# Optimization experiments

Measured on AMD Instinct MI355X. Metric: run time of the kernel, lower is better.

## Reference

```python
"""One inference step of a 2-layer hybrid streaming encoder (YOCO-style dual path).

Layer pattern (DEPTH even): first N_A = DEPTH//2 layers use chunk-causal multi-scale
retention (RetNet, chunkwise recurrent), the remaining N_B layers use forgetting
attention (FoX) reading ONE shared K/V + log-forget set projected from the residual
stream after the last retention layer (including its channel mixer). Every layer is
macaron: h += 1/2 SwiGLU(RMSNorm h); h += mixer(RMSNorm h); h += 1/2 SwiGLU(RMSNorm h).
One final RMSNorm.

Inputs:
  x_prompt   (BATCH, SEQ, D_MODEL)        first SEQ frames of BATCH new streams
  x_sample   (DEC_BATCH, DEC_SEQ, D_MODEL) next frames of DEC_BATCH running streams
  state_ret  (N_A, DEC_BATCH, RET_HEADS, RET_DK, RET_DV) retention state per A layer
  cache_k    (DEC_BATCH, PAST_LEN, FOX_HEADS, FOX_DH)  shared FoX keys
  cache_v    (DEC_BATCH, PAST_LEN, FOX_HEADS, FOX_DH)  shared FoX values
  cache_logf (DEC_BATCH, PAST_LEN, FOX_HEADS)          shared per-row log forget gate
  + weights.
Returns tuple:
  y_prompt          (BATCH, SEQ, D_MODEL)
  y_sample          (DEC_BATCH, DEC_SEQ, D_MODEL)
  state_ret_prompt  (N_A, BATCH, RET_HEADS, RET_DK, RET_DV)
  k_prompt          (BATCH, SEQ, FOX_HEADS, FOX_DH)
  v_prompt          (BATCH, SEQ, FOX_HEADS, FOX_DH)
  logf_prompt       (BATCH, SEQ, FOX_HEADS)
  state_ret_sample  (N_A, DEC_BATCH, RET_HEADS, RET_DK, RET_DV)
  k_sample          (DEC_BATCH, DEC_SEQ, FOX_HEADS, FOX_DH)
  v_sample          (DEC_BATCH, DEC_SEQ, FOX_HEADS, FOX_DH)
  logf_sample       (DEC_BATCH, DEC_SEQ, FOX_HEADS)
"""
import jax, jax.numpy as jnp
from jax import lax

D_MODEL = 1024
BATCH = 16
SEQ = 4096
DEPTH = 2
DEC_BATCH = 32
DEC_SEQ = 64
PAST_LEN = 1024

CHUNK = 64
N_A = DEPTH // 2
N_B = DEPTH - N_A
RET_HEADS = 4
RET_DK = D_MODEL // RET_HEADS
RET_DV = 2 * RET_DK
RET_V = RET_HEADS * RET_DV
FOX_HEADS = 16
FOX_DH = D_MODEL // FOX_HEADS
FOX_W = FOX_HEADS * FOX_DH
D_FF = 2816
Q_BLOCK = 128
ROPE_BASE = 10000.0
EPS = 1e-6


def rmsnorm(x, g):
    xf = x.astype(jnp.float32)
    y = xf * lax.rsqrt(jnp.mean(xf * xf, axis=-1, keepdims=True) + EPS) * g.astype(jnp.float32)
    return y.astype(x.dtype)


def swiglu_ffn(h, g, w_in, w_out):
    gate, up = jnp.split(rmsnorm(h, g) @ w_in, 2, axis=-1)
    return (jax.nn.silu(gate) * up) @ w_out


def rope(x, pos):
    half = x.shape[-1] // 2
    inv = ROPE_BASE ** (-jnp.arange(half, dtype=jnp.float32) / half)
    ang = pos.astype(jnp.float32)[:, None] * inv[None, :]
    cos, sin = jnp.cos(ang)[None, :, None, :], jnp.sin(ang)[None, :, None, :]
    xf = x.astype(jnp.float32)
    x1, x2 = xf[..., :half], xf[..., half:]
    return jnp.concatenate([x1 * cos - x2 * sin, x1 * sin + x2 * cos], axis=-1)


def retention_log_gamma():
    return jnp.log1p(-jnp.exp2(-5.0 - jnp.arange(RET_HEADS, dtype=jnp.float32)))


def retention_chunk(S, q, k, v, log_gamma):
    c = q.shape[1]
    pos = jnp.arange(c, dtype=jnp.float32)
    dist = jnp.abs(pos[:, None] - pos[None, :])
    decay_intra = jnp.exp(log_gamma[:, None, None] * dist)
    scores = jnp.einsum('bchd,bshd->bhcs', q, k) * decay_intra[None]
    intra = jnp.einsum('bhcs,bshe->bche', scores, v)
    q_decay = jnp.exp(log_gamma[None, :] * (pos[:, None] + 1.0))
    inter = jnp.einsum('bchd,bhde->bche', q, S) * q_decay[None, :, :, None]
    k_decay = jnp.exp(log_gamma[None, :] * (c - 1.0 - pos[:, None]))
    S_new = jnp.exp(log_gamma * c)[None, :, None, None] * S + jnp.einsum(
        'bchd,bche->bhde', k * k_decay[None, :, :, None], v)
    return S_new, intra + inter


def retention_mixer(h, S0, pos, chunk_len, w_in, gn_g, w_out):
    B, L, _ = h.shape
    q, k, v, g = jnp.split(h @ w_in, [D_MODEL, 2 * D_MODEL, 2 * D_MODEL + RET_V], axis=-1)
    q = rope(q.reshape(B, L, RET_HEADS, RET_DK), pos) * (RET_DK ** -0.5)
    k = rope(k.reshape(B, L, RET_HEADS, RET_DK), pos)
    v = v.reshape(B, L, RET_HEADS, RET_DV).astype(jnp.float32)
    n = L // chunk_len
    to_chunks = lambda t: jnp.moveaxis(t.reshape(B, n, chunk_len, *t.shape[2:]), 1, 0)
    log_gamma = retention_log_gamma()
    S_fin, o = lax.scan(lambda S, qkv: retention_chunk(S, qkv[0], qkv[1], qkv[2], log_gamma),
                        S0.astype(jnp.float32), (to_chunks(q), to_chunks(k), to_chunks(v)))
    o = jnp.moveaxis(o, 0, 1).reshape(B, L, RET_HEADS, RET_DV)
    mu = jnp.mean(o, axis=-1, keepdims=True)
    var = jnp.mean(jnp.square(o - mu), axis=-1, keepdims=True)
    o = ((o - mu) * lax.rsqrt(var + EPS)).reshape(B, L, RET_V) * gn_g.astype(jnp.float32)
    o = (jax.nn.silu(g.astype(jnp.float32)) * o).astype(h.dtype)
    return o @ w_out, S_fin


def fox_kv(h, kv_g, w_kvf, b_f):
    B, L, _ = h.shape
    k, v, fl = jnp.split(rmsnorm(h, kv_g) @ w_kvf, [FOX_W, 2 * FOX_W], axis=-1)
    logf = jax.nn.log_sigmoid(fl.astype(jnp.float32) + b_f.astype(jnp.float32))
    return (k.reshape(B, L, FOX_HEADS, FOX_DH), v.reshape(B, L, FOX_HEADS, FOX_DH), logf)


def fox_block(q_blk, c_blk, qpos, k, v, cumf, kpos):
    s = jnp.einsum('bqhd,bkhd->bhqk', q_blk, k).astype(jnp.float32) * (FOX_DH ** -0.5)
    s = s + jnp.swapaxes(c_blk, 1, 2)[..., None] - jnp.swapaxes(cumf, 1, 2)[:, :, None, :]
    s = jnp.where((qpos[:, None] >= kpos[None, :])[None, None], s, -jnp.inf)
    p = jax.nn.softmax(s, axis=-1)
    return jnp.einsum('bhqk,bkhd->bqhd', p.astype(v.dtype), v)


def fox_mixer(h, w_q, w_out, k, v, cumf, kpos, qpos, c_q):
    B, L, _ = h.shape
    q = (h @ w_q).reshape(B, L, FOX_HEADS, FOX_DH)
    nb = max(L // Q_BLOCK, 1)
    qb = L // nb
    blocks = (jnp.moveaxis(q.reshape(B, nb, qb, FOX_HEADS, FOX_DH), 1, 0),
              jnp.moveaxis(c_q.reshape(B, nb, qb, FOX_HEADS), 1, 0),
              qpos.reshape(nb, qb))
    o = lax.map(lambda a: fox_block(a[0], a[1], a[2], k, v, cumf, kpos), blocks)
    o = jnp.moveaxis(o, 0, 1).reshape(B, L, FOX_W)
    return o @ w_out


def trunk(x, pos, chunk_len, ret_S0, past, p):
    h = x
    L = x.shape[1]
    ret_states = []
    k_new = v_new = logf_new = None
    k_all = v_all = cumf_all = kpos = c_q = None
    for layer in range(DEPTH):
        h = h + 0.5 * swiglu_ffn(h, p['ffn1_g'][layer], p['ffn1_w_in'][layer], p['ffn1_w_out'][layer])
        hn = rmsnorm(h, p['mix_g'][layer])
        if layer < N_A:
            y, S = retention_mixer(hn, ret_S0[layer], pos, chunk_len,
                                   p['ret_w_in'][layer], p['ret_gn_g'][layer], p['ret_w_out'][layer])
            ret_states.append(S)
        else:
            j = layer - N_A
            y = fox_mixer(hn, p['fox_w_q'][j], p['fox_w_out'][j], k_all, v_all, cumf_all, kpos, pos, c_q)
        h = h + y
        h = h + 0.5 * swiglu_ffn(h, p['ffn2_g'][layer], p['ffn2_w_in'][layer], p['ffn2_w_out'][layer])
        if layer == N_A - 1:
            k_new, v_new, logf_new = fox_kv(h, p['kv_g'], p['fox_w_kvf'], p['fox_b_f'])
            if past is None:
                k_all, v_all, logf_all = k_new, v_new, logf_new
            else:
                k_all = jnp.concatenate([past[0].astype(k_new.dtype), k_new], axis=1)
                v_all = jnp.concatenate([past[1].astype(v_new.dtype), v_new], axis=1)
                logf_all = jnp.concatenate([past[2].astype(jnp.float32), logf_new], axis=1)
            cumf_all = jnp.cumsum(logf_all, axis=1)
            n_keys = k_all.shape[1]
            kpos = jnp.arange(n_keys)
            c_q = cumf_all[:, n_keys - L:]
    return (rmsnorm(h, p['final_g']), jnp.stack(ret_states), k_new, v_new, logf_new)


def setup_inputs(seed: int = 0) -> dict:
    key = jax.random.key(seed)
    ks = jax.random.split(key, 24)
    nrm = lambda k, shape, scale: jax.random.normal(k, shape, jnp.float32) * scale
    gain = lambda k, shape: 1.0 + 0.05 * jax.random.normal(k, shape, jnp.float32)
    return {
        'x_prompt': nrm(ks[0], (BATCH, SEQ, D_MODEL), 1.0),
        'x_sample': nrm(ks[1], (DEC_BATCH, DEC_SEQ, D_MODEL), 1.0),
        'state_ret': nrm(ks[2], (N_A, DEC_BATCH, RET_HEADS, RET_DK, RET_DV), 0.1),
        'cache_k': nrm(ks[3], (DEC_BATCH, PAST_LEN, FOX_HEADS, FOX_DH), 1.0),
        'cache_v': nrm(ks[4], (DEC_BATCH, PAST_LEN, FOX_HEADS, FOX_DH), 1.0),
        'cache_logf': jax.nn.log_sigmoid(3.0 + nrm(ks[5], (DEC_BATCH, PAST_LEN, FOX_HEADS), 1.0)),
        'ffn1_g': gain(ks[6], (DEPTH, D_MODEL)),
        'ffn1_w_in': nrm(ks[7], (DEPTH, D_MODEL, 2 * D_FF), D_MODEL ** -0.5),
        'ffn1_w_out': nrm(ks[8], (DEPTH, D_FF, D_MODEL), D_FF ** -0.5),
        'mix_g': gain(ks[9], (DEPTH, D_MODEL)),
        'ffn2_g': gain(ks[10], (DEPTH, D_MODEL)),
        'ffn2_w_in': nrm(ks[11], (DEPTH, D_MODEL, 2 * D_FF), D_MODEL ** -0.5),
        'ffn2_w_out': nrm(ks[12], (DEPTH, D_FF, D_MODEL), D_FF ** -0.5),
        'ret_w_in': nrm(ks[13], (N_A, D_MODEL, 2 * D_MODEL + 2 * RET_V), D_MODEL ** -0.5),
        'ret_gn_g': gain(ks[14], (N_A, RET_V)),
        'ret_w_out': nrm(ks[15], (N_A, RET_V, D_MODEL), RET_V ** -0.5),
        'kv_g': gain(ks[16], (D_MODEL,)),
        'fox_w_kvf': nrm(ks[17], (D_MODEL, 2 * FOX_W + FOX_HEADS), D_MODEL ** -0.5),
        'fox_b_f': jnp.linspace(1.0, 5.0, FOX_HEADS, dtype=jnp.float32) + nrm(ks[18], (FOX_HEADS,), 0.1),
        'fox_w_q': nrm(ks[19], (N_B, D_MODEL, FOX_W), D_MODEL ** -0.5),
        'fox_w_out': nrm(ks[20], (N_B, FOX_W, D_MODEL), FOX_W ** -0.5),
        'final_g': gain(ks[21], (D_MODEL,)),
    }


def reference(x_prompt, x_sample, state_ret, cache_k, cache_v, cache_logf,
              ffn1_g, ffn1_w_in, ffn1_w_out, mix_g, ffn2_g, ffn2_w_in, ffn2_w_out,
              ret_w_in, ret_gn_g, ret_w_out, kv_g, fox_w_kvf, fox_b_f, fox_w_q, fox_w_out, final_g):
    p = {'ffn1_g': ffn1_g, 'ffn1_w_in': ffn1_w_in, 'ffn1_w_out': ffn1_w_out, 'mix_g': mix_g,
         'ffn2_g': ffn2_g, 'ffn2_w_in': ffn2_w_in, 'ffn2_w_out': ffn2_w_out,
         'ret_w_in': ret_w_in, 'ret_gn_g': ret_gn_g, 'ret_w_out': ret_w_out,
         'kv_g': kv_g, 'fox_w_kvf': fox_w_kvf, 'fox_b_f': fox_b_f,
         'fox_w_q': fox_w_q, 'fox_w_out': fox_w_out, 'final_g': final_g}
    b_p, l_p = x_prompt.shape[0], x_prompt.shape[1]
    l_s = x_sample.shape[1]
    past_len = cache_k.shape[1]
    S0_prompt = jnp.zeros((N_A, b_p, RET_HEADS, RET_DK, RET_DV), jnp.float32)
    y_prompt, state_ret_prompt, k_prompt, v_prompt, logf_prompt = trunk(
        x_prompt, jnp.arange(l_p), CHUNK, S0_prompt, None, p)
    y_sample, state_ret_sample, k_sample, v_sample, logf_sample = trunk(
        x_sample, past_len + jnp.arange(l_s), l_s, state_ret, (cache_k, cache_v, cache_logf), p)
    return (y_prompt, y_sample, state_ret_prompt, k_prompt, v_prompt, logf_prompt,
            state_ret_sample, k_sample, v_sample, logf_sample)
```

## Files before the change

kernel.hip:

```cpp
#include <hip/hip_runtime.h>
#include <cstdio>
#include <cstdint>
namespace pg8 {
#define PG8_LAS __attribute__((address_space(3)))
typedef unsigned short bf16_t;
typedef short bf16x8 __attribute__((ext_vector_type(8)));
typedef float f32x4 __attribute__((ext_vector_type(4)));
typedef unsigned u32x4 __attribute__((ext_vector_type(4)));
constexpr int BM = 256, BK = 64, HALF = 128, HTB = HALF * BK * 2  , STAGE_BYTES = 8 * HTB, NXCD = 8, WGM = 8;

__host__ __device__ __forceinline__ int lds_byte(int r, int c) { const int st = (r >> 4) * 2 + (c >> 5), rr = r & 15, cc = c & 31, ob = rr * 64 + cc * 2; return st * 1024 + (ob ^ (((ob >> 9) & 1) << 5)); }
__host__ __device__ __forceinline__ void stage_rc(int b, int& R, int& C) { const int st = b / 1024, sb = b % 1024, swz = sb ^ (((sb >> 9) & 1) << 5); R = (st >> 1) * 16 + swz / 64; C = (st & 1) * 32 + (swz % 64) / 2; }
__host__ __device__ __forceinline__ int perm32(int rho) { const int n = rho >> 4, i = rho & 15; return 8 * (i >> 2) + 4 * n + (i & 3); }

struct Unit { int pm, pn; };
struct Gemm { const bf16_t* A; const bf16_t* Bt; int M, N, K; };

struct StaticOrder {
    int nM, nN, nwg, G, c;
    __host__ __device__ void init(int M, int N, int G_, int c_) { nM = M / BM; nN = N / BM; nwg = nM * nN; G = G_; c = c_; }
    __host__ __device__ bool next(int i, Unit& u) const {
        const long L = (long)i * G + c; if (L >= nwg) return false;
        int wgid = (int)L; { const int q = nwg / NXCD, r = nwg % NXCD, xcd = wgid % NXCD, off = wgid / NXCD; wgid = (xcd < r ? xcd * (q + 1) : r * (q + 1) + (xcd - r) * q) + off; }
        const int nig = WGM * nN, gid = wgid / nig, fm = gid * WGM, gsz = (nM - fm) < WGM ? (nM - fm) : WGM;
// ... 167 lines not shown
typedef unsigned short bf16;
typedef short bf16x8 __attribute__((ext_vector_type(8)));
typedef short s16x4 __attribute__((ext_vector_type(4)));
typedef short v4i16_t __attribute__((ext_vector_type(4)));
typedef float f32x4 __attribute__((ext_vector_type(4)));
typedef float f32x16 __attribute__((ext_vector_type(16)));
typedef unsigned u32x4 __attribute__((ext_vector_type(4)));
typedef unsigned u32x2 __attribute__((ext_vector_type(2)));
typedef float f32x2_t __attribute__((ext_vector_type(2)));
typedef __bf16 bf16x2_t __attribute__((ext_vector_type(2)));
typedef unsigned char uchar;

constexpr int NWAVES = 8, NTHR = 512;
constexpr int D = 1024, TP = 65536, TS = 2048, T = TP + TS, FF = 2816, SEQ = 4096, DSEQ = 64, PAST = 1024, KSAMP = PAST + DSEQ;
constexpr int NB_P = 16, NB_S = 32;
constexpr float EPS = 1e-6f;
constexpr float LOG2E = 1.4426950408889634f;
constexpr int LDS_BYTES = 159744;

constexpr size_t O_Y = 0, O_SRP = 69206016, O_KP = 77594624, O_VP = 144703488, O_LFP = 211812352, O_SRS = 212860928,
                 O_KS = 229638144, O_VS = 231735296, O_LFS = 233832448;
constexpr size_t SZ_WIN = (size_t)5632 * 1024 * 2, SZ_WOUT = (size_t)1024 * 2816 * 2, SZ_ACT = (size_t)T * 1024 * 2;
constexpr size_t WS_WIN = 1u << 20;
constexpr size_t WS_WOUT = WS_WIN + 4 * SZ_WIN;
constexpr size_t WS_RIN = WS_WOUT + 4 * SZ_WOUT;
constexpr size_t WS_ROUT = WS_RIN + (size_t)6144 * 1024 * 2;
constexpr size_t WS_KVF = WS_ROUT + (size_t)1024 * 2048 * 2;
constexpr size_t WS_WQ = WS_KVF + (size_t)2304 * 1024 * 2;
constexpr size_t WS_WO = WS_WQ + (size_t)1024 * 1024 * 2;
constexpr size_t WS_ROPE = WS_WO + (size_t)1024 * 1024 * 2;
constexpr size_t WS_SSQ = WS_ROPE + (size_t)4096 * 256 * 4;
constexpr size_t WS_BIASP = WS_SSQ + (size_t)T * 16 * 4;
constexpr size_t WS_BIASS = WS_BIASP + (size_t)256 * 4096 * 4;
constexpr size_t WS_HB = WS_BIASS + (size_t)512 * KSAMP * 4;
constexpr size_t WS_R = WS_HB + SZ_ACT;
constexpr size_t SZ_HID = (size_t)T * FF * 2, K2B_BYTES = (size_t)(TP + NB_S * KSAMP) * 1024 * 2;
constexpr size_t R_HID = 0, R_VO = 0, R_G = 2 * SZ_ACT, R_QF = 0, R_K2B = SZ_HID, R_V2B = R_K2B + K2B_BYTES;
constexpr size_t WS_END = WS_R + R_V2B + K2B_BYTES;
static_assert(R_G + 2 * SZ_ACT <= R_V2B + K2B_BYTES, "retention overlay");
static_assert(SZ_ACT <= SZ_HID && SZ_HID % 256 == 0, "qf overlay");
static_assert(WS_END <= (size_t)1073741824, "ws size");
static_assert(WS_HB % 256 == 0 && WS_R % 256 == 0 && WS_ROPE % 256 == 0 && WS_SSQ % 256 == 0, "align");

DI unsigned pk(float lo, float hi) { f32x2_t v = {lo, hi}; bf16x2_t b = __builtin_convertvector(v, bf16x2_t); return __builtin_bit_cast(unsigned, b); }
DI float bflo(unsigned w) { return __uint_as_float(w << 16); }
DI float bfhi(unsigned w) { return __uint_as_float(w & 0xffff0000u); }
DI float ex2(float x) { return __builtin_amdgcn_exp2f(x); }
DI float silu_f(float x) { return x * __builtin_amdgcn_rcpf(1.0f + __expf(-x)); }
DI float wave_sum(float v) {
#pragma unroll
    for (int o = 1; o < 64; o <<= 1) v += __shfl_xor(v, o);
    return v;
}
DI float row_rstd(const float* ssq, int row) {
    const f32x4* p = (const f32x4*)(ssq + (size_t)row * 16);
    const f32x4 a = p[0], b = p[1], c = p[2], d = p[3];
    const float s = (((a[0] + a[1]) + (a[2] + a[3])) + ((b[0] + b[1]) + (b[2] + b[3]))) + (((c[0] + c[1]) + (c[2] + c[3])) + ((d[0] + d[1]) + (d[2] + d[3])));
    return __builtin_amdgcn_rsqf(s * (1.0f / 1024.0f) + EPS);
}

namespace pg8 {
struct EpiSwiGLU {
    static constexpr bool PERM = true, AFTER_DRAIN = false;
    bf16_t* O; const LAS float* rl;
    __device__ __forceinline__ void operator()(const f32x4 (&acc)[2][2][4][2], const Unit& u, int wr, int wc, int fr, int fq, int ui) const {
        const int row0 = u.pm * BM + wr * 64 + fr, col0 = u.pn * 128 + wc * 32 + 8 * fq;
        const LAS float* rlu = rl + ui * 256 + wr * 64 + fr;
#pragma unroll
        for (int ai = 0; ai < 2; ++ai)
#pragma unroll
            for (int m = 0; m < 4; ++m) {
                const int row = row0 + ai * HALF + m * 16; const float rs = rlu[ai * HALF + m * 16];
                u32x4 w;
#pragma unroll
                for (int n = 0; n < 2; ++n) {
                    const f32x4 g = acc[ai][0][m][n] * rs, up = acc[ai][1][m][n] * rs;
                    const float h0 = silu_f(g[0]) * up[0], h1 = silu_f(g[1]) * up[1], h2 = silu_f(g[2]) * up[2], h3 = silu_f(g[3]) * up[3];
                    w[2 * n] = pk(h0, h1); w[2 * n + 1] = pk(h2, h3);
                }
                *(u32x4*)(O + (size_t)row * FF + col0) = w;
            }
    }
};
struct EpiRes {
    static constexpr bool PERM = true, AFTER_DRAIN = false;
    bf16_t* HB; float* ssq; float alpha;
    __device__ __forceinline__ void operator()(const f32x4 (&acc)[2][2][4][2], const Unit& u, int wr, int wc, int fr, int fq, int ui) const {
        const int row0 = u.pm * BM + wr * 64 + fr, col0 = u.pn * BM + wc * 32 + 8 * fq;
#pragma unroll
        for (int ai = 0; ai < 2; ++ai) {
            asm volatile("" ::: "memory");
            u32x4 pre[4][2];
#pragma unroll
            for (int m = 0; m < 4; ++m)
#pragma unroll
                for (int bj = 0; bj < 2; ++bj) pre[m][bj] = *(const u32x4*)(HB + (size_t)(row0 + ai * HALF + m * 16) * D + col0 + bj * HALF);
#pragma unroll
            for (int m = 0; m < 4; ++m) {
                const int row = row0 + ai * HALF + m * 16; float s = 0.f;
#pragma unroll
                for (int bj = 0; bj < 2; ++bj) {
                    const u32x4 pv = pre[m][bj];
                    const f32x4 h0 = {bflo(pv[0]), bfhi(pv[0]), bflo(pv[1]), bfhi(pv[1])}, h1 = {bflo(pv[2]), bfhi(pv[2]), bflo(pv[3]), bfhi(pv[3])};
                    const f32x4 o0 = h0 + acc[ai][bj][m][0] * alpha, o1 = h1 + acc[ai][bj][m][1] * alpha;
                    u32x4 w; w[0] = pk(o0[0], o0[1]); w[1] = pk(o0[2], o0[3]); w[2] = pk(o1[0], o1[1]); w[3] = pk(o1[2], o1[3]);
                    *(u32x4*)(HB + (size_t)row * D + col0 + bj * HALF) = w;
                    s += (o0[0] * o0[0] + o0[1] * o0[1]) + (o0[2] * o0[2] + o0[3] * o0[3]) + (o1[0] * o1[0] + o1[1] * o1[1]) + (o1[2] * o1[2] + o1[3] * o1[3]);
                }
                s += __shfl_xor(s, 16); s += __shfl_xor(s, 32);
                if (fq == 0) ssq[(size_t)row * 16 + u.pn * 4 + wc] = s;
            }
        }
    }
};
struct EpiRetIn {
    static constexpr bool PERM = true, AFTER_DRAIN = false;
    bf16_t *Q, *K, *V, *G; const LAS float* rl; const float* rope;
    __device__ __forceinline__ void operator()(const f32x4 (&acc)[2][2][4][2], const Unit& u, int wr, int wc, int fr, int fq, int ui) const {
        const int row0 = u.pm * BM + wr * 64 + fr, d0 = wc * 32 + 8 * fq;
        const int pn = u.pn;
        const LAS float* rlu = rl + ui * 256 + wr * 64 + fr;
#pragma unroll
        for (int ai = 0; ai < 2; ++ai)
#pragma unroll
            for (int m = 0; m < 4; ++m) {
                if (pn < 8 && (m & 1) == 0) asm volatile("" ::: "memory");
                const int row = row0 + ai * HALF + m * 16; const float rs = rlu[ai * HALF + m * 16];
                if (pn < 8) {
                    const int pos = row < TP ? (row & (SEQ - 1)) : PAST + ((row - TP) & (DSEQ - 1));
                    const float* cs = rope + (size_t)pos * 256 + d0;
                    const float sc = pn < 4 ? rs * 0.0625f : rs;
                    bf16_t* dst = (pn < 4 ? Q : K) + (size_t)row * D + (pn & 3) * 256 + d0;
                    u32x4 w1, w2;
#pragma unroll
                    for (int n = 0; n < 2; ++n) {
                        const f32x4 c = *(const f32x4*)(cs + 4 * n), s = *(const f32x4*)(cs + 128 + 4 * n);
                        const f32x4 x1 = acc[ai][0][m][n] * sc, x2 = acc[ai][1][m][n] * sc;
                        const f32x4 y1 = x1 * c - x2 * s, y2 = x1 * s + x2 * c;
                        w1[2 * n] = pk(y1[0], y1[1]); w1[2 * n + 1] = pk(y1[2], y1[3]);
                        w2[2 * n] = pk(y2[0], y2[1]); w2[2 * n + 1] = pk(y2[2], y2[3]);
                    }
                    *(u32x4*)dst = w1; *(u32x4*)(dst + 128) = w2;
                } else {
                    const bool isg = pn >= 16;
                    bf16_t* dst = (isg ? G : V) + (size_t)row * 2048 + ((pn - 8) & 7) * 256 + d0;
#pragma unroll
                    for (int bj = 0; bj < 2; ++bj) {
                        f32x4 a = acc[ai][bj][m][0] * rs, b = acc[ai][bj][m][1] * rs;
                        if (isg) { a = (f32x4){silu_f(a[0]), silu_f(a[1]), silu_f(a[2]), silu_f(a[3])}; b = (f32x4){silu_f(b[0]), silu_f(b[1]), silu_f(b[2]), silu_f(b[3])}; }
                        u32x4 w; w[0] = pk(a[0], a[1]); w[1] = pk(a[2], a[3]); w[2] = pk(b[0], b[1]); w[3] = pk(b[2], b[3]);
                        *(u32x4*)(dst + bj * HALF) = w;
                    }
                }
            }
    }
};
struct EpiKVF {
    static constexpr bool PERM = true, AFTER_DRAIN = false;
    float* out; bf16_t *K2B, *V2B; const LAS float* rl; const float* bf;
    __device__ __forceinline__ void operator()(const f32x4 (&acc)[2][2][4][2], const Unit& u, int wr, int wc, int fr, int fq, int ui) const {
        const int row0 = u.pm * BM + wr * 64 + fr, d0 = wc * 32 + 8 * fq;
        const int pn = u.pn; const bool samp = u.pm >= TP / BM;
        const LAS float* rlu = rl + ui * 256 + wr * 64 + fr;
        if (pn < 8) {
            const bool isv = pn >= 4;
            float* fbase = out + (samp ? (isv ? O_VS : O_KS) - (size_t)TP * D : (isv ? O_VP : O_KP)) + (pn & 3) * 256 + d0;
            bf16_t* bbase = (isv ? V2B : K2B) + (pn & 3) * 256 + d0;
#pragma unroll
            for (int ai = 0; ai < 2; ++ai)
#pragma unroll
                for (int m = 0; m < 4; ++m) {
                    const int row = row0 + ai * HALF + m * 16; const float rs = rlu[ai * HALF + m * 16];
                    const int brow = row + (samp ? (((row - TP) >> 6) + 1) * 1024 : 0);
                    float* fo = fbase + (size_t)row * D; bf16_t* bo = bbase + (size_t)brow * D;
#pragma unroll
                    for (int bj = 0; bj < 2; ++bj) {
                        const f32x4 a = acc[ai][bj][m][0] * rs, b = acc[ai][bj][m][1] * rs;
                        __builtin_nontemporal_store(a, (f32x4*)(fo + bj * HALF)); __builtin_nontemporal_store(b, (f32x4*)(fo + bj * HALF + 4));
                        u32x4 w; w[0] = pk(a[0], a[1]); w[1] = pk(a[2], a[3]); w[2] = pk(b[0], b[1]); w[3] = pk(b[2], b[3]);
                        *(u32x4*)(bo + bj * HALF) = w;
                    }
                }
        } else if (wc == 0 && fq < 2) {
            float* lbase = out + (samp ? O_LFS - (size_t)TP * 16 : O_LFP) + 8 * fq;
            const f32x4 bb0 = *(const f32x4*)(bf + 8 * fq), bb1 = *(const f32x4*)(bf + 8 * fq + 4);
#pragma unroll
            for (int ai = 0; ai < 2; ++ai)
#pragma unroll
                for (int m = 0; m < 4; ++m) {
                    const int row = row0 + ai * HALF + m * 16; const float rs = rlu[ai * HALF + m * 16];
                    float* lo = lbase + (size_t)row * 16;
#pragma unroll
                    for (int n = 0; n < 2; ++n) {
                        const f32x4 x = acc[ai][0][m][n] * rs + (n ? bb1 : bb0); f32x4 y;
#pragma unroll
                        for (int j = 0; j < 4; ++j) y[j] = fminf(x[j], 0.f) - __logf(1.0f + __expf(-fabsf(x[j])));
                        *(f32x4*)(lo + 4 * n) = y;
                    }
                }
        }
    }
};
struct EpiQ {
    static constexpr bool PERM = true, AFTER_DRAIN = false;
    bf16_t* O; const LAS float* rl;
    __device__ __forceinline__ void operator()(const f32x4 (&acc)[2][2][4][2], const Unit& u, int wr, int wc, int fr, int fq, int ui) const {
        const int row0 = u.pm * BM + wr * 64 + fr, col0 = u.pn * BM + wc * 32 + 8 * fq;
        const LAS float* rlu = rl + ui * 256 + wr * 64 + fr;
#pragma unroll
        for (int ai = 0; ai < 2; ++ai)
#pragma unroll
            for (int m = 0; m < 4; ++m) {
                const int row = row0 + ai * HALF + m * 16; const float rs = rlu[ai * HALF + m * 16] * (0.125f * LOG2E);
#pragma unroll
                for (int bj = 0; bj < 2; ++bj) {
                    const f32x4 a = acc[ai][bj][m][0] * rs, b = acc[ai][bj][m][1] * rs;
                    u32x4 w; w[0] = pk(a[0], a[1]); w[1] = pk(a[2], a[3]); w[2] = pk(b[0], b[1]); w[3] = pk(b[2], b[3]);
                    *(u32x4*)(O + (size_t)row * D + col0 + bj * HALF) = w;
                }
            }
    }
};
}

DI void tr_item(const float* W, int K, int N, bf16* WT, int drow0, const float* g, LAS float* scr, int k0, int n0, int lane) {
    const int n = n0 + 4 * (lane & 7);
    f32x4 v[8];
#pragma unroll
    for (int i = 0; i < 8; ++i) { const int kk = 8 * i + (lane >> 3); v[i] = (n < N) ? __builtin_nontemporal_load((const f32x4*)(W + (size_t)(k0 + kk) * N + n)) : (f32x4){0.f, 0.f, 0.f, 0.f}; }
#pragma unroll
    for (int i = 0; i < 8; ++i) { const int kk = 8 * i + (lane >> 3); const float gs = g ? g[k0 + kk] : 1.0f; LAS float* d = scr + kk * 33 + 4 * (lane & 7);
        d[0] = v[i][0] * gs; d[1] = v[i][1] * gs; d[2] = v[i][2] * gs; d[3] = v[i][3] * gs; }
    asm volatile("s_waitcnt lgkmcnt(0)" ::: "memory");
    const int c = lane & 7;
#pragma unroll
    for (int j = 0; j < 4; ++j) { const int nn = (lane >> 3) + 8 * j; const LAS float* s = scr + (8 * c) * 33 + nn;
// ... 3 lines not shown
}
DI bool tr_matrix(int& r, const float* W, int K, int N, int nblk, bf16* WT, const float* g, int mode, LAS float* scr, int lane) {
    const int items = (K / 64) * nblk;
    if (r >= items) { r -= items; return false; }
    const int kb = r / nblk, nb = r % nblk, n0 = 32 * nb;
    int drow0 = n0;
    if (mode == 1) { const int bj = n0 / FF, rem = n0 % FF; drow0 = 256 * (rem / 128) + 128 * bj + (rem % 128); }
    tr_item(W, K, N, WT, drow0, g, scr, 64 * kb, n0, lane);
    return true;
}
DI void sincos_d(double x, float& s, float& c) {
    const double n = __builtin_rint(x * 0.63661977236758134308);
    double r = __builtin_fma(-n, 1.57079632679489655800e+00, x); r = __builtin_fma(-n, 6.12323399573676603587e-17, r);
    const double r2 = r * r;
    double sp = -1.0 / 1307674368000.0; sp = sp * r2 + 1.0 / 6227020800.0; sp = sp * r2 - 1.0 / 39916800.0; sp = sp * r2 + 1.0 / 362880.0; sp = sp * r2 - 1.0 / 5040.0; sp = sp * r2 + 1.0 / 120.0; sp = sp * r2 - 1.0 / 6.0; sp = sp * r2 * r + r;
    double cp = 1.0 / 20922789888000.0; cp = cp * r2 - 1.0 / 87178291200.0; cp = cp * r2 + 1.0 / 479001600.0; cp = cp * r2 - 1.0 / 3628800.0; cp = cp * r2 + 1.0 / 40320.0; cp = cp * r2 - 1.0 / 720.0; cp = cp * r2 + 1.0 / 24.0; cp = cp * r2 - 0.5; cp = cp * r2 + 1.0;
    const int q = ((int)n) & 3;
    const double ss = (q == 0) ? sp : (q == 1) ? cp : (q == 2) ? -sp : -cp;
    const double cc = (q == 0) ? cp : (q == 1) ? -sp : (q == 2) ? -cp : sp;
    s = (float)ss; c = (float)cc;
}

constexpr int RL_OFF = 131072;
static_assert(RL_OFF + 25 * 1024 <= LDS_BYTES, "rstd table");
DI void rstd_prepass(LAS uchar* lds, const float* ssq, const pg8::StaticOrder& S, int tid) {
    LAS float* rl = (LAS float*)(lds + RL_OFF);
    pg8::Unit u; int nun = 0;
    while (nun < 25 && S.next(nun, u)) ++nun;
#pragma unroll 4
    for (int e = tid; e < nun * 256; e += NTHR) { S.next(e >> 8, u); rl[e] = row_rstd(ssq, u.pm * 256 + (e & 255)); }
    __syncthreads();
}
#define KSEL(k) (ONLY < 0 || ONLY == (k))
struct Params { const float* in[22]; float* out; unsigned char* ws; int ph_lo, ph_hi; unsigned char prog[32]; };

DI void phase_prologue(const Params& P, uchar* ws, float* out, LAS uchar* lds, int gw, int NGW, int wave, int lane) {
    LAS float* scr = (LAS float*)(lds + wave * 16384);
    constexpr int I_IN = 16 * 176, I_OUT = 44 * 32;
    constexpr int NITEMS = 4 * I_IN + 4 * I_OUT + 16 * 192 + 32 * 32 + 16 * 72 + 2 * 16 * 32;
    for (int it = gw; it < NITEMS; it += NGW) {
        int r = it; bool done = false;
#pragma unroll
        for (int f = 0; f < 4; ++f) {
            if (done) break;
            const int l = f >> 1; const bool second = f & 1;
            done = tr_matrix(r, P.in[second ? 11 : 7] + (size_t)l * 1024 * 5632, 1024, 5632, 176, (bf16*)(ws + WS_WIN + f * SZ_WIN), P.in[second ? 10 : 6] + l * 1024, 1, scr, lane);
        }
#pragma unroll
        for (int f = 0; f < 4; ++f) {
            if (done) break;
            const int l = f >> 1; const bool second = f & 1;
            done = tr_matrix(r, P.in[second ? 12 : 8] + (size_t)l * 2816 * 1024, 2816, 1024, 32, (bf16*)(ws + WS_WOUT + f * SZ_WOUT), nullptr, 0, scr, lane);
        }
        if (!done) done = tr_matrix(r, P.in[13], 1024, 6144, 192, (bf16*)(ws + WS_RIN), P.in[9], 0, scr, lane);
        if (!done) done = tr_matrix(r, P.in[15], 2048, 1024, 32, (bf16*)(ws + WS_ROUT), P.in[14], 0, scr, lane);
        if (!done) done = tr_matrix(r, P.in[17], 1024, 2064, 72, (bf16*)(ws + WS_KVF), P.in[16], 0, scr, lane);
        if (!done) done = tr_matrix(r, P.in[19], 1024, 1024, 32, (bf16*)(ws + WS_WQ), P.in[9] + 1024, 0, scr, lane);
        if (!done) done = tr_matrix(r, P.in[20], 1024, 1024, 32, (bf16*)(ws + WS_WO), nullptr, 0, scr, lane);
    }
    {
        bf16* HB = (bf16*)(ws + WS_HB); float* ssq = (float*)(ws + WS_SSQ);
        constexpr int NR = 4;
        for (int m0 = gw; m0 < T; m0 += NR * NGW) {
            f32x4 v[NR][4];
#pragma unroll
            for (int u = 0; u < NR; ++u) { const int m = m0 + u * NGW < T ? m0 + u * NGW : m0;
                const float* src = m < TP ? P.in[0] + (size_t)m * D : P.in[1] + (size_t)(m - TP) * D;
#pragma unroll
                for (int j = 0; j < 4; ++j) v[u][j] = __builtin_nontemporal_load((const f32x4*)src + lane + 64 * j); }
// ... 419 lines not shown
        const int ph = P.prog[step];
        int tid_ = threadIdx.x; asm volatile("" : "+v"(tid_));
        const int tid = tid_;
#define LWG() const int lane = tid & 63, wave = __builtin_amdgcn_readfirstlane(tid >> 6); const int gw = bx * NWAVES + wave, NGW = G * NWAVES; (void)lane; (void)gw; (void)NGW
        int G_ = gridDim.x, bx_ = blockIdx.x; asm volatile("" : "+s"(G_), "+s"(bx_));
        const int G = G_, bx = bx_;
        uchar* ws = P.ws; float* out = P.out; int zz = 0;
        asm volatile("" : "+s"(ws), "+s"(out), "+s"(zz));
#define PIN(i) (P.in[(i) + zz])
        float* H = out + O_Y; bf16* HB = (bf16*)(ws + WS_HB); float* ssq = (float*)(ws + WS_SSQ);
        bf16* HID = (bf16*)(ws + WS_R + R_HID);
        bf16* RQ = (bf16*)(out + O_KP); bf16* RK = RQ + (size_t)T * D;
        bf16* VO = (bf16*)(ws + WS_R + R_VO); bf16* GG = (bf16*)(ws + WS_R + R_G);
        bf16* QF = (bf16*)(ws + WS_R + R_QF); bf16* K2B = (bf16*)(ws + WS_R + R_K2B); bf16* V2B = (bf16*)(ws + WS_R + R_V2B);
        float* biasP = (float*)(ws + WS_BIASP); float* biasS = (float*)(ws + WS_BIASS);
        const float* rope = (const float*)(ws + WS_ROPE);
        int kind, f = 0;
        switch (ph) {
            case 0: kind = 0; break;
            case 1: kind = 1; f = 0; break;   case 2: kind = 2; f = 0; break;
            case 3: kind = 3; break;          case 4: kind = 4; break;        case 5: kind = 5; break;
            case 6: kind = 2; f = 4; break;
            case 7: kind = 1; f = 1; break;   case 8: kind = 2; f = 1; break;
            case 9: kind = 6; break;          case 10: kind = 7; break;
            case 11: kind = 1; f = 2; break;  case 12: kind = 2; f = 2; break;
            case 13: kind = 8; break;         case 14: kind = 9; break;
            case 15: kind = 2; f = 5; break;
            case 16: kind = 1; f = 3; break;  case 17: kind = 2; f = 3; break;
            case 20: kind = 11; break;
            case 19: kind = 2; f = 8; break;
            default: kind = 10; break;
        }
        if (KSEL(0) && kind == 0) {
            LWG();
            phase_prologue(P, ws, out, lds, gw, NGW, wave, lane);
        } else if (KSEL(1) && kind == 1) {
            pg8::Gemm g{HB, (const bf16*)(ws + WS_WIN + f * SZ_WIN), T, 2 * FF, D}; pg8::StaticOrder S; S.init(T, 2 * FF, G, bx);
            rstd_prepass(lds, ssq, S, tid); pg8::EpiSwiGLU E{HID, (const LAS float*)(lds + RL_OFF)};
            pg8::gemm_phase<pg8::EpiSwiGLU, pg8::StaticOrder, true, true>(lds, g, S, E);
        } else if (KSEL(2) && kind == 2) {
            const bf16* A; const bf16* Bt; int K; float alpha;
            if (f == 8) { A = HID; Bt = (const bf16*)(ws + WS_WOUT); K = FF; alpha = 0.0f; }
            else if (f < 4) { A = HID; Bt = (const bf16*)(ws + WS_WOUT + f * SZ_WOUT); K = FF; alpha = 0.5f; }
            else if (f == 4) { A = VO; Bt = (const bf16*)(ws + WS_ROUT); K = 2048; alpha = 1.0f; }
            else { A = QF; Bt = (const bf16*)(ws + WS_WO); K = D; alpha = 1.0f; }
            pg8::Gemm g{A, Bt, T, D, K}; pg8::StaticOrder S; S.init(T, D, G, bx);
            pg8::EpiRes E{HB, ssq, alpha};
            pg8::gemm_phase<pg8::EpiRes, pg8::StaticOrder, true, true>(lds, g, S, E);
        } else if (KSEL(3) && kind == 3) {
            pg8::Gemm g{HB, (const bf16*)(ws + WS_RIN), T, 6144, D}; pg8::StaticOrder S; S.init(T, 6144, G, bx);
            rstd_prepass(lds, ssq, S, tid); pg8::EpiRetIn E{RQ, RK, VO, GG, (const LAS float*)(lds + RL_OFF), rope};
            pg8::gemm_phase<pg8::EpiRetIn, pg8::StaticOrder, true, true>(lds, g, S, E);
        } else if (KSEL(4) && kind == 4) {
            for (int it = bx; it < 256 + 512; it += G) {
                const bool samp = it >= 256; const int q = samp ? it - 256 : it;
                const int sl = q & 3, h = (q >> 2) & 3, b = q >> 4;
                const float lg2 = h == 0 ? -0.04580368961312479f : h == 1 ? -0.02272007650008353f : h == 2 ? -0.011315313227834146f : -0.005646563141142063f;
                const size_t rowbase = samp ? (size_t)TP + (size_t)b * DSEQ : (size_t)b * SEQ;
                const float* S0 = samp ? PIN(2) + (size_t)(b * 4 + h) * 256 * 512 : nullptr;
                float* Sout = out + (samp ? O_SRS : O_SRP) + (size_t)(b * 4 + h) * 256 * 512;
                ret_item(lds, RQ, RK, VO, rowbase, h, sl, samp ? 1 : 64, S0, Sout, lg2);
            }
        } else if (KSEL(5) && kind == 5) {
            LWG();
            const float* gn = PIN(14); (void)gn;
            constexpr int NR = 4;
            for (int row0 = gw; row0 < T; row0 += NR * NGW) {
                u32x4 ov[NR][4], gv[NR][4];
#pragma unroll
                for (int u = 0; u < NR; ++u) { const int row = row0 + u * NGW < T ? row0 + u * NGW : row0;
                    const u32x4* op = (const u32x4*)(VO + (size_t)row * 2048 + lane * 32); const u32x4* gp = (const u32x4*)(GG + (size_t)row * 2048 + lane * 32);
#pragma unroll
                    for (int i = 0; i < 4; ++i) { ov[u][i] = op[i]; gv[u][i] = gp[i]; } }
#pragma unroll
                for (int u = 0; u < NR; ++u) {
                    const int row = row0 + u * NGW; if (row >= T) break;
                    float s = 0.f, s2 = 0.f;
#pragma unroll
                    for (int i = 0; i < 4; ++i)
#pragma unroll
                        for (int j = 0; j < 4; ++j) { const float a = bflo(ov[u][i][j]), bq = bfhi(ov[u][i][j]); s += a + bq; s2 += a * a + bq * bq; }
#pragma unroll
                    for (int o = 1; o < 16; o <<= 1) { s += __shfl_xor(s, o); s2 += __shfl_xor(s2, o); }
                    const float mu = s * (1.f / 512.f), var = fmaxf(s2 * (1.f / 512.f) - mu * mu, 0.f), rstd = __builtin_amdgcn_rsqf(var + EPS);
                    u32x4* op = (u32x4*)(VO + (size_t)row * 2048 + lane * 32);
#pragma unroll
                    for (int i = 0; i < 4; ++i) { u32x4 w;
#pragma unroll
                        for (int j = 0; j < 4; ++j) w[j] = pk((bflo(ov[u][i][j]) - mu) * rstd * bflo(gv[u][i][j]), (bfhi(ov[u][i][j]) - mu) * rstd * bfhi(gv[u][i][j]));
                        op[i] = w; }
                }
            }
        } else if (KSEL(6) && kind == 6) {
            pg8::Gemm g{HB, (const bf16*)(ws + WS_KVF), T, 2304, D}; pg8::StaticOrder S; S.init(T, 2304, G, bx);
            rstd_prepass(lds, ssq, S, tid); pg8::EpiKVF E{out, K2B, V2B, (const LAS float*)(lds + RL_OFF), PIN(18)};
            pg8::gemm_phase<pg8::EpiKVF, pg8::StaticOrder, true, true>(lds, g, S, E);
        } else if (KSEL(7) && kind == 7) {
            LWG();
            {
                const int gt = gw * 64 + lane, NGT = NGW * 64;
                constexpr int NPIECE = NB_S * PAST * D / 8; const float* in3 = PIN(3); const float* in4 = PIN(4);
                for (int p0 = gt; p0 < 2 * NPIECE; p0 += 4 * NGT) {
                    f32x4 a[4], bq[4];
#pragma unroll
                    for (int u = 0; u < 4; ++u) { const int p = p0 + u * NGT < 2 * NPIECE ? p0 + u * NGT : p0; const bool isv = p >= NPIECE; const int q = isv ? p - NPIECE : p;
                        const float* src = (isv ? in4 : in3) + (size_t)(q >> 7) * D + (q & 127) * 8; a[u] = __builtin_nontemporal_load((const f32x4*)src); bq[u] = __builtin_nontemporal_load((const f32x4*)(src + 4)); }
#pragma unroll
                    for (int u = 0; u < 4; ++u) { const int p = p0 + u * NGT; if (p >= 2 * NPIECE) break; const bool isv = p >= NPIECE; const int q = isv ? p - NPIECE : p;
                        const int row = q >> 7, c8 = q & 127; const int b_ = row >> 10, s = row & 1023;
                        u32x4 w; w[0] = pk(a[u][0], a[u][1]); w[1] = pk(a[u][2], a[u][3]); w[2] = pk(bq[u][0], bq[u][1]); w[3] = pk(bq[u][2], bq[u][3]);
                        *(u32x4*)((isv ? V2B : K2B) + ((size_t)TP + (size_t)b_ * KSAMP + s) * D + c8 * 8) = w; }
                }
            }

            for (int seq = bx; seq < 768; seq += G) {
                const bool samp = seq >= 256; const int ss = samp ? seq - 256 : seq; const int b_ = ss >> 4, h = ss & 15;
                const int L = samp ? KSAMP : SEQ, n = samp ? 3 : 8, s0 = tid * n;
                float* dst = samp ? biasS + (size_t)ss * KSAMP : biasP + (size_t)ss * SEQ;
                float v[8]; float sum = 0.f;
#pragma unroll
                for (int i = 0; i < 8; ++i) { const int s = s0 + i; float x = 0.f;
                    if (i < n && s < L) x = samp ? (s < PAST ? PIN(5)[((size_t)b_ * PAST + s) * 16 + h] : out[O_LFS + ((size_t)b_ * DSEQ + (s - PAST)) * 16 + h]) : out[O_LFP + ((size_t)b_ * SEQ + s) * 16 + h];
                    sum += x; v[i] = sum; }
                float inc = sum;
#pragma unroll
                for (int o = 1; o < 64; o <<= 1) { const float t = __shfl_up(inc, o); if (lane >= o) inc += t; }
                LAS float* wt = (LAS float*)lds;
                __syncthreads();
                if (lane == 63) wt[wave] = inc;
                __syncthreads();
                float base = inc - sum;
#pragma unroll
                for (int w2 = 0; w2 < 8; ++w2) if (w2 < wave) base += wt[w2];
#pragma unroll
                for (int i = 0; i < 8; ++i) { const int s = s0 + i; if (i < n && s < L) dst[s] = -(base + v[i]) * LOG2E; }
            }
        } else if (KSEL(8) && kind == 8) {
            pg8::Gemm g{HB, (const bf16*)(ws + WS_WQ), T, D, D}; pg8::StaticOrder S; S.init(T, D, G, bx);
            rstd_prepass(lds, ssq, S, tid); pg8::EpiQ E{QF, (const LAS float*)(lds + RL_OFF)};
            pg8::gemm_phase<pg8::EpiQ, pg8::StaticOrder, true, true>(lds, g, S, E);
        } else if (KSEL(9) && kind == 9) {
            for (int u = bx; u < 4096 + 512; u += G) {
                const bool samp = u >= 4096; const int us = u - 4096;
                int bh = samp ? us : (u & 255), qb = 15 - (u >> 8);
                if (!samp && G == 256) {
                    const int k = u >> 8, xcd = bx & 7, idx = bx >> 3, g = idx >> 2, mem = idx & 3, rr = k >> 2, kk = k & 3;
                    bh = xcd * 32 + rr * 8 + g; qb = kk == 0 ? 15 - mem : kk == 1 ? 11 - mem : kk == 2 ? mem + 4 : mem;
                }
                const int b_ = bh >> 4, h = bh & 15;
                const size_t qrow0 = samp ? (size_t)TP + b_ * DSEQ : (size_t)b_ * SEQ + qb * 256;
                const size_t krow0 = samp ? (size_t)TP + (size_t)b_ * KSAMP : (size_t)b_ * SEQ;
                fox_unit(lds, QF, K2B, V2B, QF, qrow0, samp ? 64 : 256, krow0, samp ? 17 : 4 * (qb + 1), samp ? PAST : qb * 256, h,
                         samp ? biasS + (size_t)us * KSAMP : biasP + (size_t)bh * SEQ);
            }
        } else if (KSEL(10) && kind == 10) {
            LWG();
            const float* fg = PIN(21);
            constexpr int NR = 4;
            for (int row0 = gw; row0 < T; row0 += NR * NGW) {
                u32x2 hv[NR][4]; float rsv[NR];
#pragma unroll
                for (int u = 0; u < NR; ++u) { const int row = row0 + u * NGW < T ? row0 + u * NGW : row0; const u32x2* bp = (const u32x2*)(HB + (size_t)row * D);
// ... 19 lines not shown
template __global__ void yoco_fwd_t<8>(Params); template __global__ void yoco_fwd_t<9>(Params); template __global__ void yoco_fwd_t<10>(Params);
#endif
#define yoco_fwd yoco_fwd_t<-1>
#ifndef MK_ONE_LAUNCH
#define MK_ONE_LAUNCH 1
#endif
constexpr int N_PHASES = 19;
extern "C" void kernel_launch(void* const* d_in, const int* in_sizes, int n_in, void* d_out, int out_size, void* d_ws, size_t ws_size, hipStream_t stream) {
    static int grid = 0;
    if (grid == 0) {
        if (n_in != 22 || ws_size < WS_END) { fprintf(stderr, "kernel_launch: unexpected n_in %d / ws %zu\n", n_in, ws_size); grid = -1; return; }
        int dev = 0, cus = 0, per_cu = 0;
        hipGetDevice(&dev); hipDeviceGetAttribute(&cus, hipDeviceAttributeMultiprocessorCount, dev);
        if (hipFuncSetAttribute((const void*)yoco_fwd, hipFuncAttributeMaxDynamicSharedMemorySize, LDS_BYTES) != hipSuccess) { fprintf(stderr, "kernel_launch: hipFuncSetAttribute failed\n"); grid = -1; return; }
        if (hipOccupancyMaxActiveBlocksPerMultiprocessor(&per_cu, (const void*)yoco_fwd, NTHR, LDS_BYTES) != hipSuccess || per_cu < 1) { fprintf(stderr, "kernel_launch: occupancy query says %d\n", per_cu); per_cu = 1; }
        (void)hipGetLastError();
        grid = cus * 1;
    }
    if (grid < 0) return;
    Params p{};
    for (int i = 0; i < 22; ++i) p.in[i] = (const float*)d_in[i];
    p.out = (float*)d_out; p.ws = (unsigned char*)d_ws;
#ifndef MK_PROG
#define MK_PROG 0,1,2,3,4,5,6,7,8,9,10,11,12,13,14,15,16,17,18
#endif
    const unsigned char prog[] = {MK_PROG}; const int nprog = (int)sizeof(prog);
    for (int i = 0; i < nprog && i < 32; ++i) p.prog[i] = prog[i];
#if MK_ONE_LAUNCH
    if (hipMemsetAsync(d_ws, 0, CTL_ZERO_BYTES, stream) != hipSuccess) { fprintf(stderr, "kernel_launch: hipMemsetAsync failed\n"); return; }
    p.ph_lo = 0; p.ph_hi = nprog;
    void* args[] = {&p};
    hipError_t e = hipLaunchCooperativeKernel((const void*)yoco_fwd, dim3(grid), dim3(NTHR), args, LDS_BYTES, stream);
    if (e != hipSuccess) fprintf(stderr, "cooperative launch failed: %s (grid %d)\n", hipGetErrorString(e), grid);
#else
    for (int ph = 0; ph < nprog; ++ph) { p.ph_lo = ph; p.ph_hi = ph + 1; hipLaunchKernelGGL(yoco_fwd, dim3(grid), dim3(NTHR), LDS_BYTES, stream, p); }
#endif
}
```

Baseline: 8.341 ms.

## Fuse FoX KV/forget projection into the following SwiGLU input GEMM

Places the FoX K/V/logf projection weights right after the third SwiGLU input weight slot, so one GEMM with N = 2*FF + 2304 covers both. A combined epilogue sends column tiles below 22 to the SwiGLU path and the rest to the KVF path, and the separate KVF phase is removed from the program. This saves one grid-wide phase barrier and one extra read of the normalized activations. The per-row rstd table in LDS is stored as fp16 so up to 32 units fit, which may cost a little precision in the normalization scale.

```diff
diff --git a/kernel.hip b/kernel.hip
--- a/kernel.hip
+++ b/kernel.hip
@@ -213,11 +213,12 @@
                  O_KS = 229638144, O_VS = 231735296, O_LFS = 233832448;
 constexpr size_t SZ_WIN = (size_t)5632 * 1024 * 2, SZ_WOUT = (size_t)1024 * 2816 * 2, SZ_ACT = (size_t)T * 1024 * 2;
 constexpr size_t WS_WIN = 1u << 20;
-constexpr size_t WS_WOUT = WS_WIN + 4 * SZ_WIN;
+constexpr size_t WS_KVF = WS_WIN + 4 * SZ_WIN;
+constexpr size_t WS_WOUT = WS_KVF + (size_t)2304 * 1024 * 2;
 constexpr size_t WS_RIN = WS_WOUT + 4 * SZ_WOUT;
 constexpr size_t WS_ROUT = WS_RIN + (size_t)6144 * 1024 * 2;
-constexpr size_t WS_KVF = WS_ROUT + (size_t)1024 * 2048 * 2;
-constexpr size_t WS_WQ = WS_KVF + (size_t)2304 * 1024 * 2;
+constexpr size_t WS_WQ = WS_ROUT + (size_t)1024 * 2048 * 2;
+__host__ __device__ constexpr int win_slot(int f) { return f == 2 ? 3 : (f == 3 ? 2 : f); }
 constexpr size_t WS_WO = WS_WQ + (size_t)1024 * 1024 * 2;
 constexpr size_t WS_ROPE = WS_WO + (size_t)1024 * 1024 * 2;
 constexpr size_t WS_SSQ = WS_ROPE + (size_t)4096 * 256 * 4;
@@ -253,15 +254,15 @@
 namespace pg8 {
 struct EpiSwiGLU {
     static constexpr bool PERM = true, AFTER_DRAIN = false;
-    bf16_t* O; const LAS float* rl;
+    bf16_t* O; const LAS _Float16* rl;
     __device__ __forceinline__ void operator()(const f32x4 (&acc)[2][2][4][2], const Unit& u, int wr, int wc, int fr, int fq, int ui) const {
         const int row0 = u.pm * BM + wr * 64 + fr, col0 = u.pn * 128 + wc * 32 + 8 * fq;
-        const LAS float* rlu = rl + ui * 256 + wr * 64 + fr;
+        const LAS _Float16* rlu = rl + ui * 256 + wr * 64 + fr;
 #pragma unroll
         for (int ai = 0; ai < 2; ++ai)
 #pragma unroll
             for (int m = 0; m < 4; ++m) {
-                const int row = row0 + ai * HALF + m * 16; const float rs = rlu[ai * HALF + m * 16];
+                const int row = row0 + ai * HALF + m * 16; const float rs = (float)rlu[ai * HALF + m * 16];
                 u32x4 w;
 #pragma unroll
                 for (int n = 0; n < 2; ++n) {
@@ -306,17 +307,17 @@
 };
 struct EpiRetIn {
     static constexpr bool PERM = true, AFTER_DRAIN = false;
-    bf16_t *Q, *K, *V, *G; const LAS float* rl; const float* rope;
+    bf16_t *Q, *K, *V, *G; const LAS _Float16* rl; const float* rope;
     __device__ __forceinline__ void operator()(const f32x4 (&acc)[2][2][4][2], const Unit& u, int wr, int wc, int fr, int fq, int ui) const {
         const int row0 = u.pm * BM + wr * 64 + fr, d0 = wc * 32 + 8 * fq;
         const int pn = u.pn;
-        const LAS float* rlu = rl + ui * 256 + wr * 64 + fr;
+        const LAS _Float16* rlu = rl + ui * 256 + wr * 64 + fr;
 #pragma unroll
         for (int ai = 0; ai < 2; ++ai)
 #pragma unroll
             for (int m = 0; m < 4; ++m) {
                 if (pn < 8 && (m & 1) == 0) asm volatile("" ::: "memory");
-                const int row = row0 + ai * HALF + m * 16; const float rs = rlu[ai * HALF + m * 16];
+                const int row = row0 + ai * HALF + m * 16; const float rs = (float)rlu[ai * HALF + m * 16];
                 if (pn < 8) {
                     const int pos = row < TP ? (row & (SEQ - 1)) : PAST + ((row - TP) & (DSEQ - 1));
                     const float* cs = rope + (size_t)pos * 256 + d0;
@@ -348,11 +349,11 @@
 };
 struct EpiKVF {
     static constexpr bool PERM = true, AFTER_DRAIN = false;
-    float* out; bf16_t *K2B, *V2B; const LAS float* rl; const float* bf;
+    float* out; bf16_t *K2B, *V2B; const LAS _Float16* rl; const float* bf;
     __device__ __forceinline__ void operator()(const f32x4 (&acc)[2][2][4][2], const Unit& u, int wr, int wc, int fr, int fq, int ui) const {
         const int row0 = u.pm * BM + wr * 64 + fr, d0 = wc * 32 + 8 * fq;
         const int pn = u.pn; const bool samp = u.pm >= TP / BM;
-        const LAS float* rlu = rl + ui * 256 + wr * 64 + fr;
+        const LAS _Float16* rlu = rl + ui * 256 + wr * 64 + fr;
         if (pn < 8) {
             const bool isv = pn >= 4;
             float* fbase = out + (samp ? (isv ? O_VS : O_KS) - (size_t)TP * D : (isv ? O_VP : O_KP)) + (pn & 3) * 256 + d0;
@@ -361,7 +362,7 @@
             for (int ai = 0; ai < 2; ++ai)
 #pragma unroll
                 for (int m = 0; m < 4; ++m) {
-                    const int row = row0 + ai * HALF + m * 16; const float rs = rlu[ai * HALF + m * 16];
+                    const int row = row0 + ai * HALF + m * 16; const float rs = (float)rlu[ai * HALF + m * 16];
                     const int brow = row + (samp ? (((row - TP) >> 6) + 1) * 1024 : 0);
                     float* fo = fbase + (size_t)row * D; bf16_t* bo = bbase + (size_t)brow * D;
 #pragma unroll
@@ -379,7 +380,7 @@
             for (int ai = 0; ai < 2; ++ai)
 #pragma unroll
                 for (int m = 0; m < 4; ++m) {
-                    const int row = row0 + ai * HALF + m * 16; const float rs = rlu[ai * HALF + m * 16];
+                    const int row = row0 + ai * HALF + m * 16; const float rs = (float)rlu[ai * HALF + m * 16];
                     float* lo = lbase + (size_t)row * 16;
 #pragma unroll
                     for (int n = 0; n < 2; ++n) {
@@ -392,17 +393,25 @@
         }
     }
 };
+struct EpiSwiKVF {
+    static constexpr bool PERM = true, AFTER_DRAIN = false;
+    EpiSwiGLU swi; EpiKVF kvf;
+    __device__ __forceinline__ void operator()(const f32x4 (&acc)[2][2][4][2], const Unit& u, int wr, int wc, int fr, int fq, int ui) const {
+        if (u.pn < 22) swi(acc, u, wr, wc, fr, fq, ui);
+        else { Unit u2; u2.pm = u.pm; u2.pn = u.pn - 22; kvf(acc, u2, wr, wc, fr, fq, ui); }
+    }
+};
 struct EpiQ {
     static constexpr bool PERM = true, AFTER_DRAIN = false;
-    bf16_t* O; const LAS float* rl;
+    bf16_t* O; const LAS _Float16* rl;
     __device__ __forceinline__ void operator()(const f32x4 (&acc)[2][2][4][2], const Unit& u, int wr, int wc, int fr, int fq, int ui) const {
         const int row0 = u.pm * BM + wr * 64 + fr, col0 = u.pn * BM + wc * 32 + 8 * fq;
-        const LAS float* rlu = rl + ui * 256 + wr * 64 + fr;
+        const LAS _Float16* rlu = rl + ui * 256 + wr * 64 + fr;
 #pragma unroll
         for (int ai = 0; ai < 2; ++ai)
 #pragma unroll
             for (int m = 0; m < 4; ++m) {
-                const int row = row0 + ai * HALF + m * 16; const float rs = rlu[ai * HALF + m * 16] * (0.125f * LOG2E);
+                const int row = row0 + ai * HALF + m * 16; const float rs = (float)rlu[ai * HALF + m * 16] * (0.125f * LOG2E);
 #pragma unroll
                 for (int bj = 0; bj < 2; ++bj) {
                     const f32x4 a = acc[ai][bj][m][0] * rs, b = acc[ai][bj][m][1] * rs;
@@ -452,13 +461,13 @@
 }
 
 constexpr int RL_OFF = 131072;
-static_assert(RL_OFF + 25 * 1024 <= LDS_BYTES, "rstd table");
+static_assert(RL_OFF + 32 * 512 <= LDS_BYTES - 64, "rstd table (fp16, up to 32 units per block)");
 DI void rstd_prepass(LAS uchar* lds, const float* ssq, const pg8::StaticOrder& S, int tid) {
-    LAS float* rl = (LAS float*)(lds + RL_OFF);
+    LAS _Float16* rl = (LAS _Float16*)(lds + RL_OFF);
     pg8::Unit u; int nun = 0;
-    while (nun < 25 && S.next(nun, u)) ++nun;
+    while (nun < 32 && S.next(nun, u)) ++nun;
 #pragma unroll 4
-    for (int e = tid; e < nun * 256; e += NTHR) { S.next(e >> 8, u); rl[e] = row_rstd(ssq, u.pm * 256 + (e & 255)); }
+    for (int e = tid; e < nun * 256; e += NTHR) { S.next(e >> 8, u); rl[e] = (_Float16)row_rstd(ssq, u.pm * 256 + (e & 255)); }
     __syncthreads();
 }
 #define KSEL(k) (ONLY < 0 || ONLY == (k))
@@ -474,7 +483,7 @@
         for (int f = 0; f < 4; ++f) {
             if (done) break;
             const int l = f >> 1; const bool second = f & 1;
-            done = tr_matrix(r, P.in[second ? 11 : 7] + (size_t)l * 1024 * 5632, 1024, 5632, 176, (bf16*)(ws + WS_WIN + f * SZ_WIN), P.in[second ? 10 : 6] + l * 1024, 1, scr, lane);
+            done = tr_matrix(r, P.in[second ? 11 : 7] + (size_t)l * 1024 * 5632, 1024, 5632, 176, (bf16*)(ws + WS_WIN + win_slot(f) * SZ_WIN), P.in[second ? 10 : 6] + l * 1024, 1, scr, lane);
         }
 #pragma unroll
         for (int f = 0; f < 4; ++f) {
@@ -940,7 +949,7 @@
             case 3: kind = 3; break;          case 4: kind = 4; break;        case 5: kind = 5; break;
             case 6: kind = 2; f = 4; break;
             case 7: kind = 1; f = 1; break;   case 8: kind = 2; f = 1; break;
-            case 9: kind = 6; break;          case 10: kind = 7; break;
+            case 9: kind = 1; f = 2; break;   case 10: kind = 7; break;
             case 11: kind = 1; f = 2; break;  case 12: kind = 2; f = 2; break;
             case 13: kind = 8; break;         case 14: kind = 9; break;
             case 15: kind = 2; f = 5; break;
@@ -953,9 +962,12 @@
             LWG();
             phase_prologue(P, ws, out, lds, gw, NGW, wave, lane);
         } else if (KSEL(1) && kind == 1) {
-            pg8::Gemm g{HB, (const bf16*)(ws + WS_WIN + f * SZ_WIN), T, 2 * FF, D}; pg8::StaticOrder S; S.init(T, 2 * FF, G, bx);
-            rstd_prepass(lds, ssq, S, tid); pg8::EpiSwiGLU E{HID, (const LAS float*)(lds + RL_OFF)};
-            pg8::gemm_phase<pg8::EpiSwiGLU, pg8::StaticOrder, true, true>(lds, g, S, E);
+            const int N = f == 2 ? 2 * FF + 2304 : 2 * FF;
+            pg8::Gemm g{HB, (const bf16*)(ws + WS_WIN + win_slot(f) * SZ_WIN), T, N, D}; pg8::StaticOrder S; S.init(T, N, G, bx);
+            rstd_prepass(lds, ssq, S, tid);
+            const LAS _Float16* rl = (const LAS _Float16*)(lds + RL_OFF);
+            pg8::EpiSwiKVF E{pg8::EpiSwiGLU{HID, rl}, pg8::EpiKVF{out, K2B, V2B, rl, PIN(18)}};
+            pg8::gemm_phase<pg8::EpiSwiKVF, pg8::StaticOrder, true, true>(lds, g, S, E);
         } else if (KSEL(2) && kind == 2) {
             const bf16* A; const bf16* Bt; int K; float alpha;
             if (f == 8) { A = HID; Bt = (const bf16*)(ws + WS_WOUT); K = FF; alpha = 0.0f; }
@@ -967,7 +979,7 @@
             pg8::gemm_phase<pg8::EpiRes, pg8::StaticOrder, true, true>(lds, g, S, E);
         } else if (KSEL(3) && kind == 3) {
             pg8::Gemm g{HB, (const bf16*)(ws + WS_RIN), T, 6144, D}; pg8::StaticOrder S; S.init(T, 6144, G, bx);
-            rstd_prepass(lds, ssq, S, tid); pg8::EpiRetIn E{RQ, RK, VO, GG, (const LAS float*)(lds + RL_OFF), rope};
+            rstd_prepass(lds, ssq, S, tid); pg8::EpiRetIn E{RQ, RK, VO, GG, (const LAS _Float16*)(lds + RL_OFF), rope};
             pg8::gemm_phase<pg8::EpiRetIn, pg8::StaticOrder, true, true>(lds, g, S, E);
         } else if (KSEL(4) && kind == 4) {
             for (int it = bx; it < 256 + 512; it += G) {
@@ -1009,10 +1021,6 @@
                         op[i] = w; }
                 }
             }
-        } else if (KSEL(6) && kind == 6) {
-            pg8::Gemm g{HB, (const bf16*)(ws + WS_KVF), T, 2304, D}; pg8::StaticOrder S; S.init(T, 2304, G, bx);
-            rstd_prepass(lds, ssq, S, tid); pg8::EpiKVF E{out, K2B, V2B, (const LAS float*)(lds + RL_OFF), PIN(18)};
-            pg8::gemm_phase<pg8::EpiKVF, pg8::StaticOrder, true, true>(lds, g, S, E);
         } else if (KSEL(7) && kind == 7) {
             LWG();
             {
@@ -1055,7 +1063,7 @@
             }
         } else if (KSEL(8) && kind == 8) {
             pg8::Gemm g{HB, (const bf16*)(ws + WS_WQ), T, D, D}; pg8::StaticOrder S; S.init(T, D, G, bx);
-            rstd_prepass(lds, ssq, S, tid); pg8::EpiQ E{QF, (const LAS float*)(lds + RL_OFF)};
+            rstd_prepass(lds, ssq, S, tid); pg8::EpiQ E{QF, (const LAS _Float16*)(lds + RL_OFF)};
             pg8::gemm_phase<pg8::EpiQ, pg8::StaticOrder, true, true>(lds, g, S, E);
         } else if (KSEL(9) && kind == 9) {
             for (int u = bx; u < 4096 + 512; u += G) {
@@ -1121,7 +1129,7 @@
     for (int i = 0; i < 22; ++i) p.in[i] = (const float*)d_in[i];
     p.out = (float*)d_out; p.ws = (unsigned char*)d_ws;
 #ifndef MK_PROG
-#define MK_PROG 0,1,2,3,4,5,6,7,8,9,10,11,12,13,14,15,16,17,18
+#define MK_PROG 0,1,2,3,4,5,6,7,8,9,10,12,13,14,15,16,17,18
 #endif
     const unsigned char prog[] = {MK_PROG}; const int nprog = (int)sizeof(prog);
     for (int i = 0; i < nprog && i < 32; ++i) p.prog[i] = prog[i];
```

Result: no change. 8.311 ms (-0.4%).
